# Optimization experiments

Measured on AMD Instinct MI355X. Metric: run time of the kernel, lower is better.

## Reference

```python
"""Hybrid autoregressive decoder layer: Hymba-style parallel head groups (LongNet dilated
sliding-window attention + RWKV-7 time mixing), dense SwiGLU channel mixer, adaLN conditioning.

Inputs:  x (BATCH, SEQ, D_MODEL) float32, c (BATCH, D_MODEL) float32,
         positions (BATCH, SEQ) int32, per-layer parameters with a leading DEPTH axis,
         final norm gain (D_MODEL,).
Output:  (BATCH, SEQ, D_MODEL).

Per layer:
  shift/scale/gate = Linear(SiLU(c))  (two triples: token-mixing and channel-mixing sub-layers)
  h = RMSNorm(x) * (1 + scale1) + shift1
  P = h @ W_in, columns partitioned into
      [q | k | v] (attention head group, 16 heads x 64) and
      [r | k | v | decay-lora-down | iclr-lora-down | gate-lora-down] (RWKV-7 head group, 16 heads x 64)
  y = concat(DilatedMixtureAttention(q, k, v), RWKV7(...)) @ W_out
  x = x + gate1 * y
  x = x + gate2 * SwiGLU(RMSNorm(x) * (1 + scale2) + shift2)
Final RMSNorm.
"""
import jax
import jax.numpy as jnp
from jax import lax

D_MODEL = 2048
BATCH = 2
SEQ = 16384
DEPTH = 1

HEAD_DIM = 64
MIX_WIDTH = D_MODEL
ATTN_WIDTH = MIX_WIDTH // 2
RWKV_WIDTH = MIX_WIDTH - ATTN_WIDTH
ATTN_HEADS = ATTN_WIDTH // HEAD_DIM
RWKV_HEADS = RWKV_WIDTH // HEAD_DIM
WINDOWS = (128, 512, 2048)
DILATIONS = (1, 4, 16)
ROT_DIM = HEAD_DIM // 4
ROPE_THETA = 500000.0
DECAY_LORA = 64
ICLR_LORA = 64
GATE_LORA = 160
RWKV_COLS = 3 * RWKV_WIDTH + DECAY_LORA + ICLR_LORA + GATE_LORA
IN_COLS = 3 * ATTN_WIDTH + RWKV_COLS
FFN_DIM = -(-(8 * D_MODEL) // (3 * 256)) * 256
RMS_EPS = 1e-6
GN_EPS = HEAD_DIM * 1e-5


def _rmsnorm(x, g):
    xf = x.astype(jnp.float32)
    y = xf * lax.rsqrt(jnp.mean(xf * xf, axis=-1, keepdims=True) + RMS_EPS)
    return (y * g.astype(jnp.float32)).astype(x.dtype)


def _partial_rope(t, positions):
    inv = ROPE_THETA ** (-jnp.arange(0, ROT_DIM, 2, dtype=jnp.float32) / ROT_DIM)
    ang = positions.astype(jnp.float32)[..., None] * inv
    cos = jnp.cos(ang)[:, :, None, :]
    sin = jnp.sin(ang)[:, :, None, :]
    half = ROT_DIM // 2
    r1 = t[..., :half].astype(jnp.float32)
    r2 = t[..., half:ROT_DIM].astype(jnp.float32)
    rot = jnp.concatenate([r1 * cos - r2 * sin, r2 * cos + r1 * sin], axis=-1).astype(t.dtype)
    return jnp.concatenate([rot, t[..., ROT_DIM:]], axis=-1)


def _dilated_branch(q, k, v, window, dilation):
    b, s, h, dh = q.shape
    blk = window // dilation
    unit = blk * dilation
    s_pad = -(-s // unit) * unit
    n_sub = s_pad // dilation
    nb = n_sub // blk

    def to_blocks(t):
        t = jnp.pad(t, ((0, 0), (0, s_pad - s), (0, 0), (0, 0)))
        t = t.reshape(b, n_sub, dilation, h, dh).transpose(0, 3, 2, 1, 4)
        return t.reshape(b, h, dilation, nb, blk, dh)

    def with_prev(t):
        prev = jnp.pad(t, ((0, 0), (0, 0), (0, 0), (1, 0), (0, 0), (0, 0)))[:, :, :, :-1]
        return jnp.concatenate([prev, t], axis=4)

    qb = to_blocks(q)
    kw = with_prev(to_blocks(k))
    vw = with_prev(to_blocks(v))
    scores = jnp.einsum('bhrnqd,bhrnkd->bhrnqk', qb, kw,
                        preferred_element_type=jnp.float32) * (dh ** -0.5)
    qi = jnp.arange(blk)[:, None]
    kj = jnp.arange(2 * blk)[None, :]
    steps = blk + qi - kj
    band = (steps >= 0) & (steps <= blk)
    valid = band[None] & ((jnp.arange(nb)[:, None, None] > 0) | (kj[None] >= blk))
    scores = jnp.where(valid, scores, -jnp.inf)
    m = jnp.max(scores, axis=-1, keepdims=True)
    p = jnp.exp(scores - m)
    l = jnp.sum(p, axis=-1, keepdims=True)
    o = jnp.einsum('bhrnqk,bhrnkd->bhrnqd', p, vw.astype(jnp.float32)) / l
    lse = (m + jnp.log(l))[..., 0]
    o = o.reshape(b, h, dilation, n_sub, dh).transpose(0, 3, 2, 1, 4).reshape(b, s_pad, h, dh)[:, :s]
    lse = lse.reshape(b, h, dilation, n_sub).transpose(0, 3, 2, 1).reshape(b, s_pad, h)[:, :s]
    return o, lse


def _dilated_mixture(q, k, v):
    outs, lses = zip(*[_dilated_branch(q, k, v, w, d) for w, d in zip(WINDOWS, DILATIONS)])
    wts = jax.nn.softmax(jnp.stack(lses, axis=0), axis=0)
    o = jnp.sum(wts[..., None] * jnp.stack(outs, axis=0), axis=0)
    return o.astype(q.dtype)


def _rwkv7(y, mu_shift, w0, w_decay_up, a0, w_iclr_up, w_gate_up, k_k, k_a, r_k, gn_g, gn_b):
    dt = y.dtype
    b, s, _ = y.shape
    yf = y.astype(jnp.float32)
    prev = jnp.pad(yf, ((0, 0), (1, 0), (0, 0)))[:, :-1]
    yf = yf + (prev - yf) * mu_shift
    c0 = RWKV_WIDTH
    r = yf[..., :c0]
    k = yf[..., c0:2 * c0]
    v = yf[..., 2 * c0:3 * c0]
    wl = yf[..., 3 * c0:3 * c0 + DECAY_LORA]
    al = yf[..., 3 * c0 + DECAY_LORA:3 * c0 + DECAY_LORA + ICLR_LORA]
    gl = yf[..., 3 * c0 + DECAY_LORA + ICLR_LORA:]
    w = -jax.nn.softplus(-(w0 + jnp.tanh(wl) @ w_decay_up)) - 0.5
    decay = jnp.exp(-jnp.exp(w))
    a = jax.nn.sigmoid(a0 + al @ w_iclr_up)
    g = jax.nn.sigmoid(gl) @ w_gate_up
    hd = lambda t: t.reshape(b, s, RWKV_HEADS, HEAD_DIM)
    kk = hd(k * k_k)
    kk = kk / jnp.maximum(jnp.sqrt(jnp.sum(kk * kk, axis=-1, keepdims=True)), 1e-12)
    k = k * (1.0 + (a - 1.0) * k_a)
    r_h, w_h, k_h, v_h, a_h = hd(r), hd(decay), hd(k), hd(v), hd(a)

    def step(state, inp):
        r_t, w_t, k_t, v_t, kk_t, a_t = inp
        sa = jnp.einsum('bhvk,bhk->bhv', state, -kk_t)
        state = (state * w_t[..., None, :]
                 + sa[..., :, None] * (kk_t * a_t)[..., None, :]
                 + v_t[..., :, None] * k_t[..., None, :])
        return state, jnp.einsum('bhvk,bhk->bhv', state, r_t)

    xs = tuple(jnp.moveaxis(t, 1, 0) for t in (r_h, w_h, k_h, v_h, kk, a_h))
    state0 = jnp.zeros((b, RWKV_HEADS, HEAD_DIM, HEAD_DIM), jnp.float32)
    _, outs = lax.scan(step, state0, xs)
    o = jnp.moveaxis(outs, 0, 1)
    mean = jnp.mean(o, axis=-1, keepdims=True)
    var = jnp.mean(jnp.square(o - mean), axis=-1, keepdims=True)
    o = ((o - mean) * lax.rsqrt(var + GN_EPS)).reshape(b, s, RWKV_WIDTH) * gn_g + gn_b
    bonus = jnp.sum(r_h * k_h * r_k, axis=-1, keepdims=True) * v_h
    o = (o + bonus.reshape(b, s, RWKV_WIDTH)) * g
    return o.astype(dt)


def _swiglu(h, w_gate, w_up, w_down):
    return (jax.nn.silu(h @ w_gate) * (h @ w_up)) @ w_down


def setup_inputs(seed: int = 0) -> dict:
    key = jax.random.key(seed)
    ks = jax.random.split(key, 26)
    f32 = jnp.float32
    L = DEPTH

    def nrm(k, shape, scale):
        return jax.random.normal(k, shape, f32) * scale

    return {
        'x': nrm(ks[0], (BATCH, SEQ, D_MODEL), 1.0),
        'c': nrm(ks[1], (BATCH, D_MODEL), 1.0),
        'positions': jnp.broadcast_to(jnp.arange(SEQ, dtype=jnp.int32), (BATCH, SEQ)),
        'w_ada': nrm(ks[2], (L, D_MODEL, 6 * D_MODEL), 0.5 * D_MODEL ** -0.5),
        'b_ada': nrm(ks[3], (L, 6 * D_MODEL), 0.01),
        'norm1_g': 1.0 + nrm(ks[4], (L, D_MODEL), 0.05),
        'norm2_g': 1.0 + nrm(ks[5], (L, D_MODEL), 0.05),
        'normf_g': 1.0 + nrm(ks[6], (D_MODEL,), 0.05),
        'w_in': nrm(ks[7], (L, D_MODEL, IN_COLS), D_MODEL ** -0.5),
        'w_out': nrm(ks[8], (L, MIX_WIDTH, D_MODEL), MIX_WIDTH ** -0.5),
        'mu_shift': jax.random.uniform(ks[9], (L, RWKV_COLS), f32, 0.0, 1.0),
        'w0': jax.random.uniform(ks[10], (L, RWKV_WIDTH), f32, -6.0, 1.0),
        'w_decay_up': nrm(ks[11], (L, DECAY_LORA, RWKV_WIDTH), 0.5 * DECAY_LORA ** -0.5),
        'a0': nrm(ks[12], (L, RWKV_WIDTH), 0.1),
        'w_iclr_up': nrm(ks[13], (L, ICLR_LORA, RWKV_WIDTH), 0.5 * ICLR_LORA ** -0.5),
        'w_gate_up': nrm(ks[14], (L, GATE_LORA, RWKV_WIDTH), GATE_LORA ** -0.5),
        'k_k': 0.85 + nrm(ks[15], (L, RWKV_WIDTH), 0.05),
        'k_a': 1.0 + nrm(ks[16], (L, RWKV_WIDTH), 0.05),
        'r_k': nrm(ks[17], (L, RWKV_HEADS, HEAD_DIM), 0.1),
        'gn_g': 1.0 + nrm(ks[18], (L, RWKV_WIDTH), 0.05),
        'gn_b': nrm(ks[19], (L, RWKV_WIDTH), 0.01),
        'w_ffn_gate': nrm(ks[20], (L, D_MODEL, FFN_DIM), D_MODEL ** -0.5),
        'w_ffn_up': nrm(ks[21], (L, D_MODEL, FFN_DIM), D_MODEL ** -0.5),
        'w_ffn_down': nrm(ks[22], (L, FFN_DIM, D_MODEL), FFN_DIM ** -0.5),
    }


def reference(x, c, positions, w_ada, b_ada, norm1_g, norm2_g, normf_g, w_in, w_out,
              mu_shift, w0, w_decay_up, a0, w_iclr_up, w_gate_up, k_k, k_a, r_k,
              gn_g, gn_b, w_ffn_gate, w_ffn_up, w_ffn_down):
    b, s, _ = x.shape
    for i in range(DEPTH):
        ada = (jax.nn.silu(c) @ w_ada[i] + b_ada[i])[:, None, :]
        sh1, sc1, gt1, sh2, sc2, gt2 = jnp.split(ada, 6, axis=-1)
        h = _rmsnorm(x, norm1_g[i]) * (1.0 + sc1) + sh1
        proj = h @ w_in[i]
        q = proj[..., :ATTN_WIDTH].reshape(b, s, ATTN_HEADS, HEAD_DIM)
        k = proj[..., ATTN_WIDTH:2 * ATTN_WIDTH].reshape(b, s, ATTN_HEADS, HEAD_DIM)
        v = proj[..., 2 * ATTN_WIDTH:3 * ATTN_WIDTH].reshape(b, s, ATTN_HEADS, HEAD_DIM)
        q = _partial_rope(q, positions)
        k = _partial_rope(k, positions)
        attn = _dilated_mixture(q, k, v).reshape(b, s, ATTN_WIDTH)
        rwkv = _rwkv7(proj[..., 3 * ATTN_WIDTH:], mu_shift[i], w0[i], w_decay_up[i], a0[i],
                      w_iclr_up[i], w_gate_up[i], k_k[i], k_a[i], r_k[i], gn_g[i], gn_b[i])
        mix = jnp.concatenate([attn, rwkv], axis=-1) @ w_out[i]
        x = x + gt1 * mix
        h2 = _rmsnorm(x, norm2_g[i]) * (1.0 + sc2) + sh2
        x = x + gt2 * _swiglu(h2, w_ffn_gate[i], w_ffn_up[i], w_ffn_down[i])
    return _rmsnorm(x, normf_g)
```

## Files before the change

### kernel.hip

```cpp
#include <hip/hip_runtime.h>
#include <hip/hip_cooperative_groups.h>
#include <cstdio>
#include <cstdint>
namespace cg = cooperative_groups;

#define LAS __attribute__((address_space(3)))
typedef unsigned short bf16_t;
typedef short bf16x8 __attribute__((ext_vector_type(8)));
typedef short s16x4 __attribute__((ext_vector_type(4)));
typedef float f32x4 __attribute__((ext_vector_type(4)));
typedef float f32x2 __attribute__((ext_vector_type(2)));
typedef unsigned u32x4 __attribute__((ext_vector_type(4)));
typedef unsigned u32x2 __attribute__((ext_vector_type(2)));

constexpr int BATCH = 2, SEQ = 16384, DM = 2048, T = BATCH * SEQ;
constexpr int NPROJ = 6432, LDP = 6656;
constexpr int FF = 5632;
constexpr int ADA_N = 6 * DM;
constexpr int CL = 256, NCH = SEQ / CL;
constexpr int NCHAIN = BATCH * 16;
constexpr int PC_Q = 0, PC_K = 1024, PC_V = 2048, PC_R = 3072, PC_RK = 4096, PC_RV = 5120, PC_WL = 6144, PC_AL = 6208, PC_GL = 6272;

constexpr size_t MiB = 1u << 20;
constexpr size_t WS_CTL = 0;
// ... 178 lines not shown
#pragma unroll
            for (int n = 0; n < 2; ++n) bv[bj][n] = *(const f32x4*)(bias + col0 + bj * HALF + 4 * n);
#pragma unroll
        for (int ai = 0; ai < 2; ++ai)
#pragma unroll
            for (int m = 0; m < 4; ++m) { _Float16* rowp = O + (size_t)(row0 + ai * HALF + m * 16) * 3072 + col0;
#pragma unroll
                for (int bj = 0; bj < 2; ++bj) { f32x4 v0 = acc[ai][bj][m][0] + bv[bj][0], v1 = acc[ai][bj][m][1] + bv[bj][1];
#pragma unroll
                    for (int j = 0; j < 4; ++j) { v0[j] = alpha * __builtin_amdgcn_rcpf(1.0f + __expf(-v0[j])) + beta * v0[j]; v1[j] = alpha * __builtin_amdgcn_rcpf(1.0f + __expf(-v1[j])) + beta * v1[j]; }
                    u32x4 w; w.x = pk_f16(v0[0], v0[1]); w.y = pk_f16(v0[2], v0[3]); w.z = pk_f16(v1[0], v1[1]); w.w = pk_f16(v1[2], v1[3]);
                    *(u32x4*)(rowp + bj * HALF) = w; } }
    }
};

struct EpiResid {
    static constexpr bool PERM = false;
    const float* base; float* out; const float* gate;
    __device__ __forceinline__ void operator()(f32x4 (&acc)[2][2][4][2], const Unit& u, int wr, int wc, int fr, int fq) const {
        const int row0 = u.pm * BM + wr * 64 + fr, col0 = u.pn * BM + wc * 32 + 4 * fq;
        const float* gp = gate + ((u.pm * BM) >= SEQ ? ADA_N : 0) + col0;
        f32x4 gv[2][2];
#pragma unroll
        for (int bj = 0; bj < 2; ++bj)
#pragma unroll
            for (int n = 0; n < 2; ++n) gv[bj][n] = *(const f32x4*)(gp + bj * HALF + n * 16);
#pragma unroll
        for (int ai = 0; ai < 2; ++ai)
#pragma unroll
            for (int m = 0; m < 4; ++m) { const size_t off = (size_t)(row0 + ai * HALF + m * 16) * DM + col0;
#pragma unroll
                for (int bj = 0; bj < 2; ++bj)
#pragma unroll
                    for (int n = 0; n < 2; ++n) { const f32x4 bs = *(const f32x4*)(base + off + bj * HALF + n * 16);
                        *(f32x4*)(out + off + bj * HALF + n * 16) = bs + gv[bj][n] * acc[ai][bj][m][n]; } }
    }
};

struct PanelOrder {
    int c;
    __device__ __forceinline__ bool next(int i, Unit& u) const { if (i >= 4) return false; const int x = c & 7, l = c >> 3; u.pm = x * 16 + i * 4 + (l >> 3); u.pn = l & 7; return true; }
};
template <bool MID> struct EpiResidNorm {
    static constexpr bool PERM = false;
    const float* base; float* out; const float* gate; const float* gf; unsigned* xbuf; unsigned* cnt; PG8_LAS float* ls;
    bf16_t* hb; const float* adab;
    __device__ __forceinline__ void operator()(f32x4 (&acc)[2][2][4][2], const Unit& u, int wr, int wc, int fr, int fq) const {
        const int rl0 = wr * 64 + fr, col0 = u.pn * BM + wc * 32 + 4 * fq, tid = (wr * 4 + wc) * 64 + fq * 16 + fr;
        PG8_LAS float* P = ls; PG8_LAS float* S = ls + 1024;
        const float* gp = gate + ((u.pm * BM) >= SEQ ? ADA_N : 0) + col0;
        f32x4 gv[2][2];
#pragma unroll
        for (int bj = 0; bj < 2; ++bj)
#pragma unroll
            for (int n = 0; n < 2; ++n) gv[bj][n] = *(const f32x4*)(gp + bj * HALF + n * 16);
#pragma unroll
        for (int ai = 0; ai < 2; ++ai)
#pragma unroll
            for (int m = 0; m < 4; ++m) { const int rl = rl0 + ai * HALF + m * 16; const size_t off = (size_t)(u.pm * BM + rl) * DM + col0; float ss = 0.f;
#pragma unroll
                for (int bj = 0; bj < 2; ++bj)
#pragma unroll
                    for (int n = 0; n < 2; ++n) { const f32x4 bs = *(const f32x4*)(base + off + bj * HALF + n * 16); const f32x4 o = bs + gv[bj][n] * acc[ai][bj][m][n];
                        acc[ai][bj][m][n] = o; ss += (o.x * o.x + o.y * o.y) + (o.z * o.z + o.w * o.w); }
                ss += __shfl_xor(ss, 16); ss += __shfl_xor(ss, 32);
                if (fq == 0) P[rl * 4 + wc] = ss; }
        asm volatile("s_waitcnt lgkmcnt(0)" ::: "memory"); __builtin_amdgcn_s_barrier(); asm volatile("" ::: "memory");
        if (tid < 256) { const f32x4 p4 = *(const PG8_LAS f32x4*)(P + tid * 4);
            __hip_atomic_store(xbuf + (size_t)(u.pm * 8 + u.pn) * 256 + tid, __float_as_uint((p4.x + p4.y) + (p4.z + p4.w)), __ATOMIC_RELAXED, __HIP_MEMORY_SCOPE_AGENT); }
        asm volatile("s_waitcnt vmcnt(0)" ::: "memory"); __builtin_amdgcn_s_barrier(); asm volatile("" ::: "memory");
        if (tid == 0) {
            __builtin_amdgcn_fence(__ATOMIC_RELEASE, "agent"); asm volatile("s_waitcnt vmcnt(0)" ::: "memory");
            __hip_atomic_fetch_add(cnt + 64 * u.pm, 1u, __ATOMIC_RELAXED, __HIP_MEMORY_SCOPE_AGENT);
            unsigned sp = 0;
            while (__hip_atomic_load(cnt + 64 * u.pm, __ATOMIC_RELAXED, __HIP_MEMORY_SCOPE_AGENT) < 8u) { __builtin_amdgcn_s_sleep(2); if (++sp > (1u << 22)) break; }
            __builtin_amdgcn_fence(__ATOMIC_ACQUIRE, "agent"); asm volatile("s_waitcnt vmcnt(0)" ::: "memory");
        }
        asm volatile("s_waitcnt lgkmcnt(0)" ::: "memory"); __builtin_amdgcn_s_barrier(); asm volatile("" ::: "memory");
        if (tid < 256) { float sq = 0.f;
#pragma unroll
            for (int t = 0; t < 8; ++t) sq += __uint_as_float(__hip_atomic_load(xbuf + (size_t)(u.pm * 8 + t) * 256 + tid, __ATOMIC_RELAXED, __HIP_MEMORY_SCOPE_AGENT));
            S[tid] = __builtin_amdgcn_rsqf(sq * (1.0f / DM) + 1e-6f); }
        asm volatile("s_waitcnt lgkmcnt(0)" ::: "memory"); __builtin_amdgcn_s_barrier(); asm volatile("" ::: "memory");
        f32x4 fv[2][2];
        const float* ab = adab + ((u.pm * BM) >= SEQ ? ADA_N : 0) + col0;
#pragma unroll
        for (int bj = 0; bj < 2; ++bj)
#pragma unroll
            for (int n = 0; n < 2; ++n) { fv[bj][n] = *(const f32x4*)(gf + col0 + bj * HALF + n * 16);
                if (MID) fv[bj][n] = fv[bj][n] * (*(const f32x4*)(ab + 4 * DM + bj * HALF + n * 16) + 1.0f); }
#pragma unroll
        for (int ai = 0; ai < 2; ++ai)
#pragma unroll
            for (int m = 0; m < 4; ++m) { const int rl = rl0 + ai * HALF + m * 16; const size_t off = (size_t)(u.pm * BM + rl) * DM + col0; const float rs = S[rl];
#pragma unroll
                for (int bj = 0; bj < 2; ++bj)
#pragma unroll
                    for (int n = 0; n < 2; ++n) {
                        if (MID) { const f32x4 o = acc[ai][bj][m][n]; *(f32x4*)(out + off + bj * HALF + n * 16) = o;
                            const f32x4 y = (o * rs) * fv[bj][n] + *(const f32x4*)(ab + 3 * DM + bj * HALF + n * 16); u32x2 w; w.x = cvt_pk_bf16(y.x, y.y); w.y = cvt_pk_bf16(y.z, y.w); *(u32x2*)(hb + off + bj * HALF + n * 16) = w; }
                        else *(f32x4*)(out + off + bj * HALF + n * 16) = (acc[ai][bj][m][n] * rs) * fv[bj][n]; } }
    }
};

struct EpiSwiglu {
    static constexpr bool PERM = true;
    bf16_t* O;
    __device__ __forceinline__ void operator()(f32x4 (&acc)[2][2][4][2], const Unit& u, int wr, int wc, int fr, int fq) const {
        const int row0 = u.pm * BM + wr * 64 + fr, col0 = u.pn * HALF + wc * 32 + 8 * fq;
#pragma unroll
        for (int ai = 0; ai < 2; ++ai)
#pragma unroll
            for (int m = 0; m < 4; ++m) {
                f32x4 h[2];
#pragma unroll
                for (int n = 0; n < 2; ++n) { const f32x4 gte = acc[ai][0][m][n], up = acc[ai][1][m][n];
#pragma unroll
                    for (int j = 0; j < 4; ++j) h[n][j] = gte[j] * __builtin_amdgcn_rcpf(1.0f + __expf(-gte[j])) * up[j]; }
                u32x4 w; w.x = cvt_pk_bf16(h[0][0], h[0][1]); w.y = cvt_pk_bf16(h[0][2], h[0][3]); w.z = cvt_pk_bf16(h[1][0], h[1][1]); w.w = cvt_pk_bf16(h[1][2], h[1][3]);
                *(u32x4*)(O + (size_t)(row0 + ai * HALF + m * 16) * FF + col0) = w;
            }
    }
};

template <class Epi, class Sched>
__device__ __forceinline__ void gemm_phase(PG8_LAS unsigned char* lds, const Gemm g, const Sched& S, const Epi& E, int wave_s) {
    const int tid = opaque_tid(wave_s), wid = __builtin_amdgcn_readfirstlane(tid >> 6), lane = tid & 63, wr = wid >> 2, wc = wid & 3, fr = lane & 15, fq = lane >> 4;
    const int K = g.K;
#define PG8_NT(un) ((g.kshort > 0 && ((un).pn >> 2) < 2) ? g.kshort / BK : K / BK)
    unsigned voffA[2], voffB[2];
#pragma unroll
    for (int i = 0; i < 2; ++i) { int R, C; stage_rc(tid * 16 + i * 8192, R, C); const int Rb = Epi::PERM ? ((R & ~31) + perm32(R & 31)) : R;
        voffA[i] = (unsigned)(R * g.lda + C) * 2u; voffB[i] = (unsigned)(Rb * g.ldb + C) * 2u; }
    const size_t kstep = (size_t)(BK * 2);
    const size_t hstepA = (size_t)HALF * g.lda * 2, hstepB = (size_t)HALF * g.ldb * 2;
    const size_t tstepA = 2 * hstepA, tstepB = 2 * hstepB;
    const unsigned ldsw = (unsigned)wid * 1024u;
    const int aoff = lds_byte(wr * 64 + fr, fq * 8), boff = lds_byte(wc * 32 + fr, fq * 8);
#define PG8_SA(b, h) (((b) * 2 + (h)) * HTB)
#define PG8_SB(b, h) ((4 + (b) * 2 + (h)) * HTB)
#define PG8_STAGE(bufoff, gbase, voff) do { _Pragma("unroll") for (int _i = 0; _i < 2; ++_i) \
        __builtin_amdgcn_global_load_lds((const unsigned*)((const char*)(gbase) + (voff)[_i]), (PG8_LAS unsigned*)(lds + (bufoff) + ldsw + _i * 8192), 16, 0, 0); } while (0)
#define PG8_LDA(dst, b, h) do { _Pragma("unroll") for (int m = 0; m < 4; ++m) _Pragma("unroll") for (int k = 0; k < 2; ++k) dst[m][k] = *(const PG8_LAS bf16x8*)(lds + PG8_SA(b, h) + aoff + m * 2048 + k * 1024); } while (0)
#define PG8_LDB(dst, b, h) do { _Pragma("unroll") for (int n = 0; n < 2; ++n) _Pragma("unroll") for (int k = 0; k < 2; ++k) dst[n][k] = *(const PG8_LAS bf16x8*)(lds + PG8_SB(b, h) + boff + n * 2048 + k * 1024); } while (0)
#define PG8_MMA(ai, bj, At, Bt) do { __builtin_amdgcn_s_setprio(1); _Pragma("unroll") for (int m = 0; m < 4; ++m) _Pragma("unroll") for (int n = 0; n < 2; ++n) _Pragma("unroll") for (int k = 0; k < 2; ++k) \
        acc[ai][bj][m][n] = __builtin_amdgcn_mfma_f32_16x16x32_bf16(Bt[n][k], At[m][k], acc[ai][bj][m][n], 0, 0, 0); __builtin_amdgcn_s_setprio(0); } while (0)
#define PG8_WAIT_V(n) asm volatile("s_waitcnt vmcnt(" #n ")" ::: "memory")
#define PG8_WAIT_L(n) asm volatile("s_waitcnt lgkmcnt(" #n ")" ::: "memory")
#define PG8_BAR __builtin_amdgcn_s_barrier()
#define PG8_SCHED __builtin_amdgcn_sched_barrier(0)
    Unit cur, nxt; int ui = 0;
    if (!S.next(0, cur)) return;
    int nt = PG8_NT(cur);
    f32x4 acc[2][2][4][2];
#pragma unroll
    for (int a = 0; a < 2; ++a)
#pragma unroll
        for (int b = 0; b < 2; ++b)
#pragma unroll
            for (int m = 0; m < 4; ++m)
#pragma unroll
                for (int n = 0; n < 2; ++n) acc[a][b][m][n] = (f32x4){0.f, 0.f, 0.f, 0.f};
    bf16x8 At[4][2], B0[2][2], B1[2][2];
    const char* cA = (const char*)g.A + (size_t)cur.pm * tstepA + (size_t)((cur.pn >> 2) * g.agrp) * 2; const char* cB = (const char*)g.Bt + (size_t)cur.pn * tstepB;
    PG8_STAGE(PG8_SB(0, 0), cB, voffB); PG8_STAGE(PG8_SB(0, 1), cB + hstepB, voffB); PG8_STAGE(PG8_SA(0, 0), cA, voffA); PG8_STAGE(PG8_SA(0, 1), cA + hstepA, voffA);
    if (wr == 1) PG8_BAR;
    PG8_WAIT_V(2); PG8_BAR;
    PG8_STAGE(PG8_SB(1, 0), cB + kstep, voffB); PG8_STAGE(PG8_SA(1, 0), cA + kstep, voffA); PG8_STAGE(PG8_SB(1, 1), cB + hstepB + kstep, voffB);
    PG8_WAIT_V(6); PG8_BAR;
    for (;;) {
        const bool has_next = S.next(ui + 1, nxt);
        const char* nA = has_next ? (const char*)g.A + (size_t)nxt.pm * tstepA + (size_t)((nxt.pn >> 2) * g.agrp) * 2 : cA; const char* nB = has_next ? (const char*)g.Bt + (size_t)nxt.pn * tstepB : cB;
        for (int t = 0; t < nt; t += 2) {
            const bool last = (t == nt - 2);
            const char* a1 = cA + (size_t)(t + 1) * kstep;
            const char* a2 = last ? nA : cA + (size_t)(t + 2) * kstep; const char* b2 = last ? nB : cB + (size_t)(t + 2) * kstep;
            const char* a3 = a2 + kstep; const char* b3 = b2 + kstep;
            PG8_LDB(B0, 0, 0); PG8_LDB(B1, 0, 1); PG8_SCHED; PG8_LDA(At, 0, 0); PG8_STAGE(PG8_SA(1, 1), a1 + hstepA, voffA);
            PG8_WAIT_V(8); PG8_WAIT_L(0); PG8_BAR; PG8_MMA(0, 0, At, B0); PG8_MMA(0, 1, At, B1); PG8_BAR; PG8_SCHED;
            PG8_LDA(At, 0, 1); PG8_STAGE(PG8_SB(0, 0), b2, voffB); PG8_STAGE(PG8_SB(0, 1), b2 + hstepB, voffB); PG8_STAGE(PG8_SA(0, 0), a2, voffA);
            PG8_WAIT_V(8); PG8_WAIT_L(0); PG8_BAR; PG8_MMA(1, 0, At, B0); PG8_MMA(1, 1, At, B1); PG8_BAR; PG8_SCHED;
            PG8_LDB(B0, 1, 0); PG8_LDB(B1, 1, 1); PG8_SCHED; PG8_LDA(At, 1, 0); PG8_STAGE(PG8_SA(0, 1), a2 + hstepA, voffA);
            PG8_WAIT_V(8); PG8_WAIT_L(0); PG8_BAR; PG8_MMA(0, 0, At, B0); PG8_MMA(0, 1, At, B1); PG8_BAR; PG8_SCHED;
// ... 328 lines not shown
#pragma unroll
    for (int j = 0; j < 4; ++j) {
        const int qs2 = a.n * 128 + 16 * w + 4 * q + j;
        const size_t orow = (size_t)a.b * SEQ + (size_t)qs2 * a.dl + a.res;
        bf16_t* op_ = ob + orow * 1024 + a.h * 64 + r;
        op_[0] = (bf16_t)(o.c01[j] & 0xffffu); op_[16] = (bf16_t)(o.c01[j] >> 16); op_[32] = (bf16_t)(o.c23[j] & 0xffffu); op_[48] = (bf16_t)(o.c23[j] >> 16);
    }
    if (q == 0) lse[(size_t)a.u * 128 + 16 * w + r] = o.lsev;
}
__device__ __forceinline__ void attn_phase(LAS unsigned char* lds, int ubeg, int ustride, int ucnt, const bf16_t* proj, bf16_t* op01, bf16_t* op2, float* lse, int tid) {
#define ATT_LDS_BARRIER() do { asm volatile("s_waitcnt lgkmcnt(0)" ::: "memory"); __builtin_amdgcn_s_barrier(); asm volatile("" ::: "memory"); } while (0)
    LAS bf16_t* Vt = (LAS bf16_t*)(lds + ATT_VT_OFF);
    const int lane = tid & 63, w = __builtin_amdgcn_readfirstlane(tid >> 6), r = lane & 15, q = lane >> 4;
    for (int idx = tid; idx < 64 * 16; idx += 512) { const int d = idx >> 4, cc = idx & 15; *(LAS unsigned*)(Vt + d * VT_STRIDE + 256 + 2 * cc) = 0u; }
    __syncthreads();
    if (ucnt <= 0) return;
    u32x4 kv[4], vv[4]; bf16x8 qn[2];
#define ATT_LOADQ(dst, au) do { const size_t qrow_ = (size_t)(au).b * SEQ + (size_t)((au).n * 128 + 16 * w + r) * (au).dl + (au).res; \
        dst[0] = *(const bf16x8*)(proj + qrow_ * LDP + PC_Q + (au).h * 64 + 8 * q); dst[1] = *(const bf16x8*)(proj + qrow_ * LDP + PC_Q + (au).h * 64 + 32 + 8 * q); } while (0)
    { const AttnUnit a0 = attn_decode(ubeg); ATT_LOADQ(qn, a0); attn_load(a0, proj, tid, kv, vv); }
    AttnOut o;
#pragma unroll
    for (int j = 0; j < 4; ++j) { o.c01[j] = 0u; o.c23[j] = 0u; }
    o.lsev = 0.f;
    for (int i = 0; i < ucnt; ++i) {
        const AttnUnit a0 = attn_decode(ubeg + i * ustride);
        attn_stage(lds, tid, a0.n, kv, vv);
        if (i > 0) { const AttnUnit ap = attn_decode(ubeg + (i - 1) * ustride); attn_store(ap, o, op01, op2, lse, tid); }
        bf16x8 qf[2]; qf[0] = qn[0]; qf[1] = qn[1];
        { const int inext = (i + 1 < ucnt) ? i + 1 : i; const AttnUnit a1 = attn_decode(ubeg + inext * ustride); ATT_LOADQ(qn, a1); attn_load(a1, proj, tid, kv, vv); }
        ATT_LDS_BARRIER();
        attn_compute(lds, a0, qf, o, tid);
        ATT_LDS_BARRIER();
    }
    { const AttnUnit ap = attn_decode(ubeg + (ucnt - 1) * ustride); attn_store(ap, o, op01, op2, lse, tid); }
#undef ATT_LDS_BARRIER
#undef ATT_LOADQ
    __syncthreads();
}

__global__ void __launch_bounds__(512, 2) mk_fwd(Args a) {
    extern __shared__ __attribute__((aligned(16))) unsigned char lds_raw[];
    cg::grid_group grid = cg::this_grid();
    LAS unsigned char* lds = (LAS unsigned char*)lds_raw;
    const int G = gridDim.x, bx = blockIdx.x;
    const int NGW = G * 8, NGT = G * 512;
#define PH_IDS const int tid = opaque_tid(wave_s), lane = tid & 63, wave = wave_s, gw = bx * 8 + wave, gt = bx * 512 + tid; (void)lane; (void)gw; (void)gt; (void)wave; PH_WS
#define PH_WS __attribute__((address_space(1))) unsigned char* ws = (__attribute__((address_space(1))) unsigned char*)a.ws; asm volatile("" : "+s"(ws)); float* const outp = a.out
#define ctl ((unsigned*)(ws + WS_CTL))
#define x_in ((const float*)a.in[I_X])
#define adap ((float*)(ws + WS_ADAP))
#define ada ((float*)(ws + WS_ADA))
#define rope ((float*)(ws + WS_ROPE))
#define kkn ((float*)(ws + WS_KKN))
#define lse ((float*)(ws + WS_LSE))
#define WdT ((bf16_t*)(ws + WS_WLORA))
#define WaT (WdT + 1024 * 256)
#define WgT (WdT + 2 * 1024 * 256)
#define WinT ((bf16_t*)(ws + WS_WIN))
#define WoutT ((bf16_t*)(ws + WS_WOUT))
#define WguT ((bf16_t*)(ws + WS_WGU))
#define WdownT ((bf16_t*)(ws + WS_WDOWN))
#define lact ((bf16_t*)(ws + WS_LACT))
#define cs ((float*)(ws + WS_CS))
#define sinit ((float*)(ws + WS_SINIT))
#define proj ((bf16_t*)(ws + WS_PROJ))
#define hid ((bf16_t*)(ws + WS_PROJ))
#define hbuf ((bf16_t*)(ws + WS_HBUF))
#define mix ((bf16_t*)(ws + WS_MIX))
#define op2 ((bf16_t*)(ws + WS_OP2))
#define lz ((_Float16*)outp)
#define lbias ((float*)(ws + WS_ADA + 512 * 1024))
#define IN(k) (a.ph_lo <= (k) && (k) < a.ph_hi)
#ifndef MK_PROBE
#define MK_PROBE -1
#endif
#define REPS(k) for (int rep_ = 0; rep_ < ((MK_PROBE == (k)) ? 2 : 1); ++rep_)
    volatile LAS unsigned* bst = (volatile LAS unsigned*)(lds + 140032);
    const int wave_s = __builtin_amdgcn_readfirstlane((int)threadIdx.x >> 6);
    if (threadIdx.x == 0) { bst[0] = 0u; bst[1] = 0u; }
    __syncthreads();
    XcdBarrier xbar; xbar.bar = (unsigned*)(a.ws + WS_CTL) + 4096; xbar.x = 0; xbar.st = bst;
    if (a.ph_hi - a.ph_lo > 1) xbar = xcd_barrier_post((unsigned*)(a.ws + WS_CTL) + 4096, bst, threadIdx.x == 0);
#define SYNC(k) do { if (IN(k) && IN((k) + 1)) { if ((k) == 0) grid.sync(); else xcd_barrier(xbar, wave_s); } } while (0)

    if (IN(0)) {
        PH_IDS;
        LAS float* scr = (LAS float*)(lds + wave * 16384);
        constexpr int I_IN = 32 * 201, I_OUT = 32 * 64, I_G = 32 * 176, I_D = 88 * 64, I_LD = 4 * 32, I_LG = 4 * 32;
        constexpr int NITEMS = I_IN + I_OUT + 2 * I_G + I_D + 2 * I_LD + I_LG;
        for (int it = gw; it < NITEMS; it += NGW) {
            int r_ = it;
            if (r_ < I_IN) { const int kb = r_ / 201, nb = r_ % 201; transpose_item((const float*)a.in[I_WIN], DM, NPROJ, WinT, DM, 32 * nb, 64 * kb, 32 * nb, scr, lane); continue; } r_ -= I_IN;
            if (r_ < I_OUT) { const int kb = r_ / 64, nb = r_ % 64; transpose_item((const float*)a.in[I_WOUT], DM, DM, WoutT, DM, 32 * nb, 64 * kb, 32 * nb, scr, lane); continue; } r_ -= I_OUT;
            if (r_ < I_G) { const int kb = r_ / 176, nb = r_ % 176, n0 = 32 * nb; transpose_item((const float*)a.in[I_FG], DM, FF, WguT, DM, 256 * (n0 / 128) + (n0 % 128), 64 * kb, n0, scr, lane); continue; } r_ -= I_G;
            if (r_ < I_G) { const int kb = r_ / 176, nb = r_ % 176, n0 = 32 * nb; transpose_item((const float*)a.in[I_FU], DM, FF, WguT, DM, 256 * (n0 / 128) + 128 + (n0 % 128), 64 * kb, n0, scr, lane); continue; } r_ -= I_G;
            if (r_ < I_D) { const int kb = r_ / 64, nb = r_ % 64; transpose_item((const float*)a.in[I_FD], FF, DM, WdownT, FF, 32 * nb, 64 * kb, 32 * nb, scr, lane); continue; } r_ -= I_D;
            if (r_ < I_LD) { const int kb = r_ / 32, nb = r_ % 32; transpose_item((const float*)a.in[I_WDEC], 64, 1024, WdT, 256, 32 * nb, 64 * kb, 32 * nb, scr, lane); continue; } r_ -= I_LD;
            if (r_ < I_LD) { const int kb = r_ / 32, nb = r_ % 32; transpose_item((const float*)a.in[I_WICLR], 64, 1024, WaT, 256, 32 * nb, 64 * kb, 32 * nb, scr, lane); continue; } r_ -= I_LD;
            { const int kb = r_ / 32, nb = r_ % 32; transpose_item((const float*)a.in[I_WGATE], 160, 1024, WgT, 256, 32 * nb, 64 * kb, 32 * nb, scr, lane); }
        }
        { u32x4* z = (u32x4*)(WinT + (size_t)NPROJ * DM); for (int idx = gt; idx < (LDP - NPROJ) * DM * 2 / 16; idx += NGT) z[idx] = (u32x4){0u, 0u, 0u, 0u}; }
        for (int idx = gt; idx < 3072; idx += NGT) lbias[idx] = (idx < 1024) ? ((const float*)a.in[I_W0])[idx] : (idx < 2048) ? ((const float*)a.in[I_A0])[idx - 1024] : 0.f;
        {
            const float* wada = (const float*)a.in[I_WADA]; const float* cvec = (const float*)a.in[I_C];
            for (int it = bx; it < 768; it += G) {
                const int ks = it / 6, cb = it % 6, n = cb * 2048 + tid * 4;
                f32x4 s0 = {0.f, 0.f, 0.f, 0.f}, s1 = {0.f, 0.f, 0.f, 0.f};
#pragma unroll
                for (int kk = 0; kk < 16; ++kk) { const int k = ks * 16 + kk; const f32x4 wv = *(const f32x4*)(wada + (size_t)k * ADA_N + n);
                    const float c0 = cvec[k], c1 = cvec[DM + k]; const float e0 = c0 * sigmoidf_(c0), e1 = c1 * sigmoidf_(c1); s0 += wv * e0; s1 += wv * e1; }
                *(f32x4*)(adap + (size_t)(ks * 2 + 0) * ADA_N + n) = s0; *(f32x4*)(adap + (size_t)(ks * 2 + 1) * ADA_N + n) = s1;
            }
        }
        {
            const int* pos = (const int*)a.in[I_POS];
            for (int idx = gt; idx < T * 8; idx += NGT) {
                const int row = idx >> 3, i = idx & 7;
                const float inv = (float)exp(-(double)i * 0.125 * 13.122363377404328);
                const float ang = (float)pos[row] * inv;
                const double ad = (double)ang; const double nq = rint(ad * 0.6366197723675814); const double rr = ad - nq * 1.5707963267948966; const double r2 = rr * rr;
                const double sn = rr * (1.0 + r2 * (-1.0 / 6 + r2 * (1.0 / 120 + r2 * (-1.0 / 5040 + r2 * (1.0 / 362880 + r2 * (-1.0 / 39916800 + r2 * (1.0 / 6227020800.0)))))));
                const double cn = 1.0 + r2 * (-0.5 + r2 * (1.0 / 24 + r2 * (-1.0 / 720 + r2 * (1.0 / 40320 + r2 * (-1.0 / 3628800 + r2 * (1.0 / 479001600 + r2 * (-1.0 / 87178291200.0)))))));
                const int qd = ((int)nq) & 3;
                const double cv = (qd == 0) ? cn : (qd == 1) ? -sn : (qd == 2) ? -cn : sn;
                const double sv = (qd == 0) ? sn : (qd == 1) ? cn : (qd == 2) ? -sn : -cn;
                rope[(size_t)row * 16 + i] = (float)cv; rope[(size_t)row * 16 + 8 + i] = (float)sv;
            }
        }
    }
    SYNC(0);
    if (IN(1)) {
        PH_IDS;
        const float* bada = (const float*)a.in[I_BADA];
        for (int id4 = gt; id4 < 4 * 2 * ADA_N; id4 += NGT) {
            const int idx = id4 >> 2, part = id4 & 3, b = idx / ADA_N, n = idx % ADA_N;
            float s0 = 0.f, s1 = 0.f, s2 = 0.f, s3 = 0.f;
#pragma unroll
            for (int k = 0; k < 32; k += 4) {
                s0 += adap[(size_t)((part * 32 + k + 0) * 2 + b) * ADA_N + n]; s1 += adap[(size_t)((part * 32 + k + 1) * 2 + b) * ADA_N + n];
                s2 += adap[(size_t)((part * 32 + k + 2) * 2 + b) * ADA_N + n]; s3 += adap[(size_t)((part * 32 + k + 3) * 2 + b) * ADA_N + n]; }
            float sm = (s0 + s1) + (s2 + s3);
            sm += __shfl_xor(sm, 1); sm += __shfl_xor(sm, 2);
            if (part == 0) ada[idx] = sm + bada[n];
        }
    }
    SYNC(1);
    if (IN(2)) { PH_IDS; norm_rows_mod(x_in, hbuf, (const float*)a.in[I_N1G], ada + 1 * DM, ada + 0 * DM, gw, NGW, lane); }
    SYNC(2);
    REPS(3) if (IN(3)) {
        PH_WS;
        pg8::Gemm g{hbuf, WinT, T, LDP, DM, DM, DM, 0, 0}; pg8::StaticOrder S; S.init(T, LDP, G, bx);
        pg8::EpiProj E{proj, LDP, rope};
        pg8::gemm_phase<pg8::EpiProj, pg8::StaticOrder>(lds, g, S, E, wave_s);
    }
    SYNC(3);
    if (IN(4)) {
        PH_IDS;
        const float* mu = (const float*)a.in[I_MU]; const float* k_k = (const float*)a.in[I_KK];
        for (int row = gw; row < T; row += NGW) {
            const bool first = (row % SEQ) == 0;
            const bf16_t* pr = proj + (size_t)row * LDP; const bf16_t* pp = pr - LDP;
            { const int c0 = 16 * lane; float ss = 0.f;
              const u32x4 k0 = *(const u32x4*)(pr + PC_RK + c0), k1 = *(const u32x4*)(pr + PC_RK + c0 + 8);
              u32x4 p0 = {0u, 0u, 0u, 0u}, p1 = {0u, 0u, 0u, 0u};
              if (!first) { p0 = *(const u32x4*)(pp + PC_RK + c0); p1 = *(const u32x4*)(pp + PC_RK + c0 + 8); }
#pragma unroll
              for (int e = 0; e < 16; ++e) {
                  const unsigned cw = (e < 8) ? k0[e >> 1] : k1[(e - 8) >> 1], pw = (e < 8) ? p0[e >> 1] : p1[(e - 8) >> 1];
                  const float kc = (e & 1) ? __uint_as_float(cw & 0xffff0000u) : __uint_as_float(cw << 16);
                  const float kp = (e & 1) ? __uint_as_float(pw & 0xffff0000u) : __uint_as_float(pw << 16);
                  const float k = kc + (kp - kc) * mu[1024 + c0 + e];
                  const float t = k * k_k[c0 + e]; ss += t * t; }
              ss += __shfl_xor(ss, 1); ss += __shfl_xor(ss, 2);
              if ((lane & 3) == 0) kkn[(size_t)row * 16 + (lane >> 2)] = 1.0f / fmaxf(sqrtf(ss), 1e-12f); }
#pragma unroll
            for (int i = 0; i < 12; ++i) {
                const int d = lane + 64 * i; int src = -1, mode = 0;
                if (d < 64) { src = PC_WL + d; mode = 0; } else if (d >= 256 && d < 320) { src = PC_AL + (d - 256); mode = 1; } else if (d >= 512 && d < 672) { src = PC_GL + (d - 512); mode = 2; }
                float val = 0.f;
                if (src >= 0) { const float yc = bf2f(pr[src]); const float yp = first ? 0.f : bf2f(pp[src]); const float y = yc + (yp - yc) * mu[src - 3072];
                    val = (mode == 0) ? tanhf(y) : (mode == 1) ? y : sigmoidf_(y); }
                lact[(size_t)row * 768 + d] = (bf16_t)f2bf(val);
            }
        }
    }
    SYNC(4);
    if (IN(5)) {
        PH_WS; pg8::StaticOrder S; S.init(T, 3072, G, bx);
        pg8::Gemm g{lact, WdT, T, 3072, 256, 768, 256, 256, 128};
        pg8::EpiLora E{lz, lbias};
        pg8::gemm_phase<pg8::EpiLora, pg8::StaticOrder>(lds, g, S, E, wave_s);
    }
    SYNC(5);
#define MK_SCANPTRS ScanPtrs sp{proj, lz, kkn, (const float*)a.in[I_MU], (const float*)a.in[I_KK], (const float*)a.in[I_KA], (const float*)a.in[I_RK], (const float*)a.in[I_GNG], (const float*)a.in[I_GNB], cs, sinit, mix}
    REPS(6) if (IN(6)) {
        PH_IDS; MK_SCANPTRS;
        LAS float* W = (LAS float*)(lds + wave * 16384);
        for (int it = gw; it < 2 * NCHAIN * NCH; it += NGW) { const int which = it / (NCHAIN * NCH), cc = it % (NCHAIN * NCH);
            if (which == 0) scan_item<0, 8>(W, sp, cc / NCH, cc % NCH, lane); else scan_item<1, 8>(W, sp, cc / NCH, cc % NCH, lane); }
    }
    SYNC(6);
    REPS(7) if (IN(7)) {
        PH_IDS;
        if (bx < NCHAIN) { scan_combine((LAS float*)lds, cs, sinit, bx, tid); __syncthreads(); }
        int ubeg, ustride, ucnt;
        if (G == 256) { const int j = bx - NCHAIN;
            if (bx < NCHAIN) { ubeg = 192 * 51 + 32 * 50 + bx * 28; ucnt = 28; } else if (j < 192) { ubeg = j * 51; ucnt = 51; } else { ubeg = 192 * 51 + (j - 192) * 50; ucnt = 50; } ustride = 1; }
        else { ubeg = bx; ustride = G; ucnt = (ATT_UNITS - bx + G - 1) / G; }
        attn_phase(lds, ubeg, ustride, ucnt, proj, hbuf, op2, lse, tid);
    }
    SYNC(7);
    REPS(8) if (IN(8)) {
        PH_IDS; MK_SCANPTRS;
        LAS float* W = (LAS float*)(lds + wave * 16384);
        for (int it = gw; it < NCHAIN * NCH; it += NGW) scan_item<2, 8>(W, sp, it / NCH, it % NCH, lane);
        const int gt2 = bx * 512 + opaque_tid(wave_s);
        for (int idx0 = gt2; idx0 < T * 128; idx0 += 4 * NGT) {
            float l0[4], l1[4], l2[4]; u32x4 o0[4], o1[4], o2[4];
#pragma unroll
            for (int k = 0; k < 4; ++k) {
                const int idx = idx0 + k * NGT; const int row = idx >> 7, c8 = idx & 127, h = c8 >> 3;
                const int bb_ = row / SEQ, s_ = row % SEQ, ub_ = (bb_ * 16 + h) * 384;
                l0[k] = lse[(size_t)(ub_ + 0 * 128 + (s_ >> 7)) * 128 + (s_ & 127)];
                l1[k] = lse[(size_t)(ub_ + 1 * 128 + (s_ & 3) * 32 + (s_ >> 9)) * 128 + ((s_ >> 2) & 127)];
                l2[k] = lse[(size_t)(ub_ + 2 * 128 + (s_ & 15) * 8 + (s_ >> 11)) * 128 + ((s_ >> 4) & 127)];
                o0[k] = *(const u32x4*)(hbuf + (size_t)row * 1024 + c8 * 8); o1[k] = *(const u32x4*)(hbuf + (size_t)T * 1024 + (size_t)row * 1024 + c8 * 8); o2[k] = *(const u32x4*)(op2 + (size_t)row * 1024 + c8 * 8);
            }
#pragma unroll
            for (int k = 0; k < 4; ++k) {
                const int idx = idx0 + k * NGT; const int row = idx >> 7, c8 = idx & 127;
                const float mxl = fmaxf(l0[k], fmaxf(l1[k], l2[k]));
                float w0 = __expf(l0[k] - mxl), w1 = __expf(l1[k] - mxl), w2 = __expf(l2[k] - mxl); const float wi = 1.0f / (w0 + w1 + w2); w0 *= wi; w1 *= wi; w2 *= wi;
                u32x4 ov;
#pragma unroll
                for (int e = 0; e < 4; ++e) {
                    const float lo = w0 * __uint_as_float(o0[k][e] << 16) + w1 * __uint_as_float(o1[k][e] << 16) + w2 * __uint_as_float(o2[k][e] << 16);
                    const float hi = w0 * __uint_as_float(o0[k][e] & 0xffff0000u) + w1 * __uint_as_float(o1[k][e] & 0xffff0000u) + w2 * __uint_as_float(o2[k][e] & 0xffff0000u);
                    ov[e] = pk2(lo, hi); }
                *(u32x4*)(mix + (size_t)row * DM + c8 * 8) = ov;
            }
        }
    }
    SYNC(8);
    if (IN(9)) {
        PH_WS;
        pg8::Gemm g{mix, WoutT, T, DM, DM, DM, DM, 0, 0};
        if (G == 256) {
            pg8::PanelOrder S{bx};
            pg8::EpiResidNorm<true> E{x_in, outp, ada + 2 * DM, (const float*)a.in[I_N2G], (unsigned*)(ws + WS_ADAP + 1 * MiB), ctl + 16384 + 8192, (LAS float*)(lds + 131072), hbuf, ada};
            pg8::gemm_phase<pg8::EpiResidNorm<true>, pg8::PanelOrder>(lds, g, S, E, wave_s);
        } else {
            pg8::StaticOrder S; S.init(T, DM, G, bx);
            pg8::EpiResid E{x_in, outp, ada + 2 * DM};
            pg8::gemm_phase<pg8::EpiResid, pg8::StaticOrder>(lds, g, S, E, wave_s);
        }
    }
    SYNC(9);
    if (IN(10) && G != 256) { PH_IDS; norm_rows_mod(outp, hbuf, (const float*)a.in[I_N2G], ada + 4 * DM, ada + 3 * DM, gw, NGW, lane); }
    if (G != 256) SYNC(10);
    REPS(11) if (IN(11)) {
        PH_WS;
        pg8::Gemm g{hbuf, WguT, T, 2 * FF, DM, DM, DM, 0, 0}; pg8::StaticOrder S; S.init(T, 2 * FF, G, bx);
        pg8::EpiSwiglu E{hid};
        pg8::gemm_phase<pg8::EpiSwiglu, pg8::StaticOrder>(lds, g, S, E, wave_s);
    }
    SYNC(11);
    if (IN(12)) {
        PH_WS;
        pg8::Gemm g{hid, WdownT, T, DM, FF, FF, FF, 0, 0};
        if (G == 256) {
            pg8::PanelOrder S{bx};
            pg8::EpiResidNorm<false> E{outp, outp, ada + 5 * DM, (const float*)a.in[I_NFG], (unsigned*)(ws + WS_ADAP), ctl + 16384, (LAS float*)(lds + 131072), nullptr, ada};
            pg8::gemm_phase<pg8::EpiResidNorm<false>, pg8::PanelOrder>(lds, g, S, E, wave_s);
        } else {
            pg8::StaticOrder S; S.init(T, DM, G, bx);
            pg8::EpiResid E{outp, outp, ada + 5 * DM};
            pg8::gemm_phase<pg8::EpiResid, pg8::StaticOrder>(lds, g, S, E, wave_s);
        }
    }
    if (G != 256) SYNC(12);
    if (IN(13) && G != 256) {
        PH_IDS;
        const float* gf = (const float*)a.in[I_NFG];
        for (int row = gw; row < T; row += NGW) {
            f32x4* xr = (f32x4*)(outp + (size_t)row * DM) + lane;
            f32x4 v[8]; float ss = 0.f;
#pragma unroll
            for (int j = 0; j < 8; ++j) { v[j] = xr[64 * j]; ss += (v[j].x * v[j].x + v[j].y * v[j].y) + (v[j].z * v[j].z + v[j].w * v[j].w); }
            const float rstd = 1.0f / sqrtf(wave_sum(ss) * (1.0f / DM) + 1e-6f);
#pragma unroll
            for (int j = 0; j < 8; ++j) { const f32x4 g4 = *(const f32x4*)(gf + 4 * lane + 256 * j); xr[64 * j] = (v[j] * rstd) * g4; }
        }
    }
#undef IN
#undef SYNC
}

#ifndef MK_PER_PHASE
#define MK_PER_PHASE 0
#endif
constexpr int N_PHASES = 14;
extern "C" void kernel_launch(void* const* d_in, const int* in_sizes, int n_in, void* d_out, int out_size, void* d_ws, size_t ws_size, hipStream_t stream) {
    static int grid = 0;
    if (grid == 0) {
        if (n_in != 24 || in_sizes[0] != T * DM || out_size != T * DM || ws_size < WS_END) { fprintf(stderr, "kernel_launch: unexpected shapes: n_in %d in0 %d out %d ws %zu (need %zu)\n", n_in, n_in > 0 ? in_sizes[0] : -1, out_size, ws_size, (size_t)WS_END); grid = -1; return; }
        int dev = 0, cus = 0, per_cu = 0;
        if (hipGetDevice(&dev) != hipSuccess || hipDeviceGetAttribute(&cus, hipDeviceAttributeMultiprocessorCount, dev) != hipSuccess) { fprintf(stderr, "kernel_launch: device query failed\n"); grid = -1; return; }
        if (hipFuncSetAttribute((const void*)mk_fwd, hipFuncAttributeMaxDynamicSharedMemorySize, LDS_BYTES) != hipSuccess) { fprintf(stderr, "kernel_launch: hipFuncSetAttribute failed\n"); grid = -1; return; }
        if (hipOccupancyMaxActiveBlocksPerMultiprocessor(&per_cu, (const void*)mk_fwd, 512, LDS_BYTES) != hipSuccess || per_cu < 1) { fprintf(stderr, "kernel_launch: occupancy query says %d\n", per_cu); per_cu = 1; }
        (void)hipGetLastError();
        grid = cus * per_cu;
    }
    if (grid < 0) return;
    if (hipMemsetAsync((char*)d_ws + WS_CTL, 0, 1 * MiB, stream) != hipSuccess) { fprintf(stderr, "kernel_launch: memset failed\n"); return; }
    Args a{};
    for (int i = 0; i < 24; ++i) a.in[i] = d_in[i];
    a.out = (float*)d_out; a.ws = (unsigned char*)d_ws;
#if MK_PER_PHASE
    for (int ph = 0; ph < N_PHASES; ++ph) {
        a.ph_lo = ph; a.ph_hi = ph + 1;
        hipLaunchKernelGGL(mk_fwd, dim3(grid), dim3(512), LDS_BYTES, stream, a);
    }
#else
// ... 7 lines not shown
```

Before: 4.532 ms.

## Hoist shift loads, replace grid.sync with XCD barrier, simplify mix combine loop

The residual-norm epilogue now loads the shift vectors once per tile into registers instead of reloading them in the inner store loop. The phase-0 sync now uses the custom XCD barrier unless ph_lo is negative, so the cooperative grid.sync is skipped on the default path. The attention-branch combine loop drops its 4-way batched-load structure and goes back to a simple one-element-per-iteration loop, which removes load-level parallelism but may reduce register pressure. These are independent changes touching the epilogue, synchronisation and the combine phase.

```diff
diff --git a/kernel.hip b/kernel.hip
--- a/kernel.hip
+++ b/kernel.hip
@@ -284,13 +284,13 @@
             for (int t = 0; t < 8; ++t) sq += __uint_as_float(__hip_atomic_load(xbuf + (size_t)(u.pm * 8 + t) * 256 + tid, __ATOMIC_RELAXED, __HIP_MEMORY_SCOPE_AGENT));
             S[tid] = __builtin_amdgcn_rsqf(sq * (1.0f / DM) + 1e-6f); }
         asm volatile("s_waitcnt lgkmcnt(0)" ::: "memory"); __builtin_amdgcn_s_barrier(); asm volatile("" ::: "memory");
-        f32x4 fv[2][2];
+        f32x4 fv[2][2], sv[2][2];
         const float* ab = adab + ((u.pm * BM) >= SEQ ? ADA_N : 0) + col0;
 #pragma unroll
         for (int bj = 0; bj < 2; ++bj)
 #pragma unroll
             for (int n = 0; n < 2; ++n) { fv[bj][n] = *(const f32x4*)(gf + col0 + bj * HALF + n * 16);
-                if (MID) fv[bj][n] = fv[bj][n] * (*(const f32x4*)(ab + 4 * DM + bj * HALF + n * 16) + 1.0f); }
+                if (MID) { fv[bj][n] = fv[bj][n] * (*(const f32x4*)(ab + 4 * DM + bj * HALF + n * 16) + 1.0f); sv[bj][n] = *(const f32x4*)(ab + 3 * DM + bj * HALF + n * 16); } }
 #pragma unroll
         for (int ai = 0; ai < 2; ++ai)
 #pragma unroll
@@ -300,7 +300,7 @@
 #pragma unroll
                     for (int n = 0; n < 2; ++n) {
                         if (MID) { const f32x4 o = acc[ai][bj][m][n]; *(f32x4*)(out + off + bj * HALF + n * 16) = o;
-                            const f32x4 y = (o * rs) * fv[bj][n] + *(const f32x4*)(ab + 3 * DM + bj * HALF + n * 16); u32x2 w; w.x = cvt_pk_bf16(y.x, y.y); w.y = cvt_pk_bf16(y.z, y.w); *(u32x2*)(hb + off + bj * HALF + n * 16) = w; }
+                            const f32x4 y = (o * rs) * fv[bj][n] + sv[bj][n]; u32x2 w; w.x = cvt_pk_bf16(y.x, y.y); w.y = cvt_pk_bf16(y.z, y.w); *(u32x2*)(hb + off + bj * HALF + n * 16) = w; }
                         else *(f32x4*)(out + off + bj * HALF + n * 16) = (acc[ai][bj][m][n] * rs) * fv[bj][n]; } }
     }
 };
@@ -795,7 +795,7 @@
     __syncthreads();
     XcdBarrier xbar; xbar.bar = (unsigned*)(a.ws + WS_CTL) + 4096; xbar.x = 0; xbar.st = bst;
     if (a.ph_hi - a.ph_lo > 1) xbar = xcd_barrier_post((unsigned*)(a.ws + WS_CTL) + 4096, bst, threadIdx.x == 0);
-#define SYNC(k) do { if (IN(k) && IN((k) + 1)) { if ((k) == 0) grid.sync(); else xcd_barrier(xbar, wave_s); } } while (0)
+#define SYNC(k) do { if (IN(k) && IN((k) + 1)) { if ((k) == 0 && a.ph_lo < 0) grid.sync(); else xcd_barrier(xbar, wave_s); } } while (0)
 
     if (IN(0)) {
         PH_IDS;
@@ -928,31 +928,22 @@
         PH_IDS; MK_SCANPTRS;
         LAS float* W = (LAS float*)(lds + wave * 16384);
         for (int it = gw; it < NCHAIN * NCH; it += NGW) scan_item<2, 8>(W, sp, it / NCH, it % NCH, lane);
-        const int gt2 = bx * 512 + opaque_tid(wave_s);
-        for (int idx0 = gt2; idx0 < T * 128; idx0 += 4 * NGT) {
-            float l0[4], l1[4], l2[4]; u32x4 o0[4], o1[4], o2[4];
-#pragma unroll
-            for (int k = 0; k < 4; ++k) {
-                const int idx = idx0 + k * NGT; const int row = idx >> 7, c8 = idx & 127, h = c8 >> 3;
-                const int bb_ = row / SEQ, s_ = row % SEQ, ub_ = (bb_ * 16 + h) * 384;
-                l0[k] = lse[(size_t)(ub_ + 0 * 128 + (s_ >> 7)) * 128 + (s_ & 127)];
-                l1[k] = lse[(size_t)(ub_ + 1 * 128 + (s_ & 3) * 32 + (s_ >> 9)) * 128 + ((s_ >> 2) & 127)];
-                l2[k] = lse[(size_t)(ub_ + 2 * 128 + (s_ & 15) * 8 + (s_ >> 11)) * 128 + ((s_ >> 4) & 127)];
-                o0[k] = *(const u32x4*)(hbuf + (size_t)row * 1024 + c8 * 8); o1[k] = *(const u32x4*)(hbuf + (size_t)T * 1024 + (size_t)row * 1024 + c8 * 8); o2[k] = *(const u32x4*)(op2 + (size_t)row * 1024 + c8 * 8);
-            }
-#pragma unroll
-            for (int k = 0; k < 4; ++k) {
-                const int idx = idx0 + k * NGT; const int row = idx >> 7, c8 = idx & 127;
-                const float mxl = fmaxf(l0[k], fmaxf(l1[k], l2[k]));
-                float w0 = __expf(l0[k] - mxl), w1 = __expf(l1[k] - mxl), w2 = __expf(l2[k] - mxl); const float wi = 1.0f / (w0 + w1 + w2); w0 *= wi; w1 *= wi; w2 *= wi;
-                u32x4 ov;
-#pragma unroll
-                for (int e = 0; e < 4; ++e) {
-                    const float lo = w0 * __uint_as_float(o0[k][e] << 16) + w1 * __uint_as_float(o1[k][e] << 16) + w2 * __uint_as_float(o2[k][e] << 16);
-                    const float hi = w0 * __uint_as_float(o0[k][e] & 0xffff0000u) + w1 * __uint_as_float(o1[k][e] & 0xffff0000u) + w2 * __uint_as_float(o2[k][e] & 0xffff0000u);
-                    ov[e] = pk2(lo, hi); }
-                *(u32x4*)(mix + (size_t)row * DM + c8 * 8) = ov;
-            }
+        for (int idx = gt; idx < T * 128; idx += NGT) {
+            const int row = idx >> 7, c8 = idx & 127, h = c8 >> 3;
+            const int bb_ = row / SEQ, s_ = row % SEQ, ub_ = (bb_ * 16 + h) * 384;
+            const float l0 = lse[(size_t)(ub_ + 0 * 128 + (s_ >> 7)) * 128 + (s_ & 127)];
+            const float l1 = lse[(size_t)(ub_ + 1 * 128 + (s_ & 3) * 32 + (s_ >> 9)) * 128 + ((s_ >> 2) & 127)];
+            const float l2 = lse[(size_t)(ub_ + 2 * 128 + (s_ & 15) * 8 + (s_ >> 11)) * 128 + ((s_ >> 4) & 127)];
+            const float mxl = fmaxf(l0, fmaxf(l1, l2));
+            float w0 = __expf(l0 - mxl), w1 = __expf(l1 - mxl), w2 = __expf(l2 - mxl); const float wi = 1.0f / (w0 + w1 + w2); w0 *= wi; w1 *= wi; w2 *= wi;
+            const u32x4 o0 = *(const u32x4*)(hbuf + (size_t)row * 1024 + c8 * 8), o1 = *(const u32x4*)(hbuf + (size_t)T * 1024 + (size_t)row * 1024 + c8 * 8), o2 = *(const u32x4*)(op2 + (size_t)row * 1024 + c8 * 8);
+            u32x4 ov;
+#pragma unroll
+            for (int e = 0; e < 4; ++e) {
+                const float lo = w0 * __uint_as_float(o0[e] << 16) + w1 * __uint_as_float(o1[e] << 16) + w2 * __uint_as_float(o2[e] << 16);
+                const float hi = w0 * __uint_as_float(o0[e] & 0xffff0000u) + w1 * __uint_as_float(o1[e] & 0xffff0000u) + w2 * __uint_as_float(o2[e] & 0xffff0000u);
+                ov[e] = pk2(lo, hi); }
+            *(u32x4*)(mix + (size_t)row * DM + c8 * 8) = ov;
         }
     }
     SYNC(8);
```

New measurement: 4.496 ms. About the same (-0.8%).
